# Performance work log

Measured on AMD Instinct MI355X. Metric: run time of the kernel, lower is better.

The kernel has to match this reference:

```python
import math
import jax
import jax.numpy as jnp
from jax import lax
import numpy as np

D_MODEL = 1024
BATCH = 8
SEQ = 2048
DEPTH = 1
DEC_BATCH = 128
DEC_SEQ = 8

RWKV_WIDTH = D_MODEL // 2
RWKV_HEAD = 64
RWKV_HEADS = RWKV_WIDTH // RWKV_HEAD
RWKV_DECAY_LORA = 64
RWKV_A_LORA = 64
RWKV_GATE_LORA = 128
RWKV_LN_EPS = 1e-5 * RWKV_HEAD
GLA_HEADS = 4
GLA_KEY_WIDTH = D_MODEL // 4
GLA_VALUE_WIDTH = D_MODEL // 2
GLA_DK = GLA_KEY_WIDTH // GLA_HEADS
GLA_DV = GLA_VALUE_WIDTH // GLA_HEADS
GLA_GATE_LORA = 16
GLA_GATE_TEMP = 16.0
GLA_CHUNK = 32
FFN_HIDDEN = ((8 * D_MODEL // 3 + 127) // 128) * 128
CONV_WIDTH = 3
NORM_EPS = 1e-6
SHIFT_COLS = 3 * RWKV_WIDTH + RWKV_DECAY_LORA + RWKV_A_LORA + RWKV_GATE_LORA
GLA_COLS = 2 * GLA_KEY_WIDTH + 2 * GLA_VALUE_WIDTH + GLA_GATE_LORA
GATE_COLS = 2 * D_MODEL
IN_COLS = SHIFT_COLS + GLA_COLS + GATE_COLS


def _split(t, sizes):
    return jnp.split(t, [int(s) for s in np.cumsum(sizes)[:-1]], axis=-1)


def _rmsnorm(x, g):
    xf = x.astype(jnp.float32)
    y = xf * lax.rsqrt(jnp.mean(xf * xf, axis=-1, keepdims=True) + NORM_EPS)
    return (y * g.astype(jnp.float32)).astype(x.dtype)


def _rwkv7_recurrence(r, decay, k, v, a, b, S0):
    def step(S, inp):
        r_t, w_t, k_t, v_t, a_t, b_t = inp
        sa = jnp.einsum("bhvk,bhk->bhv", S, a_t)
        S = S * w_t[:, :, None, :] + sa[..., None] * b_t[:, :, None, :] + v_t[..., None] * k_t[:, :, None, :]
        return S, jnp.einsum("bhvk,bhk->bhv", S, r_t)
    xs = tuple(jnp.moveaxis(t.astype(jnp.float32), 1, 0) for t in (r, decay, k, v, a, b))
    S, o = lax.scan(step, S0.astype(jnp.float32), xs)
    return jnp.moveaxis(o, 0, 1), S


def _gla_chunked(q, k, v, log_a, S0):
    B, T, H, _ = q.shape
    dv = v.shape[-1]
    C = math.gcd(T, GLA_CHUNK)
    N = T // C

    def chunks(t):
        return jnp.moveaxis(t.astype(jnp.float32).reshape(B, N, C, H, t.shape[-1]), 1, 0)

    causal = jnp.tril(jnp.ones((C, C), dtype=bool))

    def step(S, inp):
        qc, kc, vc, gc = inp
        cum = jnp.cumsum(gc, axis=1)
        last = cum[:, -1]
        q_dec = qc * jnp.exp(cum)
        k_inv = kc * jnp.exp(-cum)
        scores = jnp.where(causal, jnp.einsum("bchd,bshd->bhcs", q_dec, k_inv), 0.0)
        o = jnp.einsum("bhcs,bshv->bchv", scores, vc) + jnp.einsum("bchd,bhdv->bchv", q_dec, S)
        k_end = kc * jnp.exp(last[:, None] - cum)
        S = jnp.exp(last)[..., None] * S + jnp.einsum("bshd,bshv->bhdv", k_end, vc)
        return S, o

    S, o = lax.scan(step, S0.astype(jnp.float32), (chunks(q), chunks(k), chunks(v), chunks(log_a)))
    return jnp.moveaxis(o, 0, 1).reshape(B, T, H, dv), S


def _mixer(h, shift_prev, wkv0, gla0, p, l):
    B, T, _ = h.shape
    f32 = jnp.float32
    proj = h @ p["w_in"][l]
    p_rw, p_gla, p_gate = _split(proj, [SHIFT_COLS, GLA_COLS, GATE_COLS])

    prev = jnp.concatenate([shift_prev[:, None].astype(p_rw.dtype), p_rw[:, :-1]], axis=1)
    xs = p_rw + (prev - p_rw) * p["mu_shift"][l]
    new_shift = p_rw[:, -1]
    r, k, v, lw, la, lg = _split(xs, [RWKV_WIDTH] * 3 + [RWKV_DECAY_LORA, RWKV_A_LORA, RWKV_GATE_LORA])
    w = -jax.nn.softplus(-(p["rwkv_w0"][l] + jnp.tanh(lw) @ p["rwkv_w2"][l]).astype(f32)) - 0.5
    decay = jnp.exp(-jnp.exp(w))
    a = jax.nn.sigmoid((p["rwkv_a0"][l] + la @ p["rwkv_a2"][l]).astype(f32))
    g = jax.nn.sigmoid(lg) @ p["rwkv_g2"][l]

    def heads(t):
        return t.reshape(B, T, RWKV_HEADS, RWKV_HEAD)

    rh = heads(r.astype(f32))
    vh = heads(v.astype(f32))
    ah = heads(a)
    kk = heads((k * p["rwkv_k_k"][l]).astype(f32))
    kk = kk / jnp.maximum(jnp.sqrt(jnp.sum(kk * kk, axis=-1, keepdims=True)), 1e-12)
    kh = heads(k.astype(f32) * (1.0 + (a - 1.0) * p["rwkv_k_a"][l].astype(f32)))
    o, wkv = _rwkv7_recurrence(rh, heads(decay), kh, vh, -kk, kk * ah, wkv0)
    mu = jnp.mean(o, axis=-1, keepdims=True)
    var = jnp.mean(jnp.square(o - mu), axis=-1, keepdims=True)
    o = ((o - mu) * lax.rsqrt(var + RWKV_LN_EPS)).reshape(B, T, RWKV_WIDTH)
    o = o * p["rwkv_ln_w"][l] + p["rwkv_ln_b"][l]
    bonus = jnp.sum(rh * kh * p["rwkv_r_k"][l].astype(f32), axis=-1, keepdims=True) * vh
    o = o + bonus.reshape(B, T, RWKV_WIDTH)
    y_a = (o.astype(h.dtype) * g) @ p["w_out_a"][l]

    q, kg, vg, lga, og = _split(p_gla, [GLA_KEY_WIDTH, GLA_KEY_WIDTH, GLA_VALUE_WIDTH, GLA_GATE_LORA, GLA_VALUE_WIDTH])
    log_a = jax.nn.log_sigmoid((lga @ p["gla_wg2"][l] + p["gla_bg"][l]).astype(f32)) / GLA_GATE_TEMP
    ob, gla_state = _gla_chunked(
        (q * GLA_DK ** -0.5).reshape(B, T, GLA_HEADS, GLA_DK),
        kg.reshape(B, T, GLA_HEADS, GLA_DK),
        vg.reshape(B, T, GLA_HEADS, GLA_DV),
        log_a.reshape(B, T, GLA_HEADS, GLA_DK),
        gla0)
    ob = ob * lax.rsqrt(jnp.mean(ob * ob, axis=-1, keepdims=True) + NORM_EPS) * p["gla_norm_w"][l]
    ob = ob.reshape(B, T, GLA_VALUE_WIDTH) * jax.nn.silu(og.astype(f32))
    y_b = ob.astype(h.dtype) @ p["w_out_b"][l]

    gate_a, gate_b = _split(p_gate, [D_MODEL, D_MODEL])
    merged = jax.nn.sigmoid(gate_a) * y_a + jax.nn.sigmoid(gate_b) * y_b
    return merged @ p["w_o"][l], new_shift, wkv.astype(wkv0.dtype), gla_state.astype(gla0.dtype)


def _conv_ffn(h, conv_prev, p, l):
    T = h.shape[1]
    u = h @ p["ffn_w_up"][l]
    ext = jnp.concatenate([conv_prev.astype(u.dtype), u], axis=1)
    w = p["ffn_conv_w"][l]
    c = p["ffn_conv_b"][l] + w[0] * ext[:, 0:T]
    for j in range(1, CONV_WIDTH):
        c = c + w[j] * ext[:, j:j + T]
    val, gate = _split(c, [FFN_HIDDEN, FFN_HIDDEN])
    y = (jax.nn.gelu(gate) * val) @ p["ffn_w_down"][l]
    return y, ext[:, -(CONV_WIDTH - 1):]


def _trunk(x, shift0, wkv0, gla0, conv0, p):
    s_shift, s_wkv, s_gla, s_conv = [], [], [], []
    for l in range(DEPTH):
        y, n_shift, n_wkv, n_gla = _mixer(_rmsnorm(x, p["norm_mix"][l]), shift0[l], wkv0[l], gla0[l], p, l)
        x = x + y
        y, n_conv = _conv_ffn(_rmsnorm(x, p["norm_ffn"][l]), conv0[l], p, l)
        x = x + y
        s_shift.append(n_shift)
        s_wkv.append(n_wkv)
        s_gla.append(n_gla)
        s_conv.append(n_conv)
    return (_rmsnorm(x, p["norm_final"]), jnp.stack(s_shift), jnp.stack(s_wkv),
            jnp.stack(s_gla), jnp.stack(s_conv))


def setup_inputs(seed: int = 0) -> dict:
    key = jax.random.key(seed)
    ks = iter(jax.random.split(key, 40))

    def nrm(shape, scale):
        return scale * jax.random.normal(next(ks), shape, jnp.float32)

    def unif(shape, lo, hi):
        return jax.random.uniform(next(ks), shape, jnp.float32, lo, hi)

    L = DEPTH
    F2 = 2 * FFN_HIDDEN
    return {
        "x_prompt": nrm((BATCH, SEQ, D_MODEL), 1.0),
        "x_sample": nrm((DEC_BATCH, DEC_SEQ, D_MODEL), 1.0),
        "state_rwkv_shift": nrm((L, DEC_BATCH, SHIFT_COLS), 1.0),
        "state_rwkv_wkv": nrm((L, DEC_BATCH, RWKV_HEADS, RWKV_HEAD, RWKV_HEAD), 0.3),
        "state_gla": nrm((L, DEC_BATCH, GLA_HEADS, GLA_DK, GLA_DV), 0.3),
        "state_ffn_conv": nrm((L, DEC_BATCH, CONV_WIDTH - 1, F2), 1.0),
        "norm_mix": 1.0 + nrm((L, D_MODEL), 0.05),
        "w_in": nrm((L, D_MODEL, IN_COLS), D_MODEL ** -0.5),
        "mu_shift": unif((L, SHIFT_COLS), 0.0, 1.0),
        "rwkv_w0": unif((L, RWKV_WIDTH), -4.0, 0.0),
        "rwkv_w2": nrm((L, RWKV_DECAY_LORA, RWKV_WIDTH), 0.5 * RWKV_DECAY_LORA ** -0.5),
        "rwkv_a0": nrm((L, RWKV_WIDTH), 0.1),
        "rwkv_a2": nrm((L, RWKV_A_LORA, RWKV_WIDTH), RWKV_A_LORA ** -0.5),
        "rwkv_g2": nrm((L, RWKV_GATE_LORA, RWKV_WIDTH), RWKV_GATE_LORA ** -0.5),
        "rwkv_k_k": 0.85 + nrm((L, RWKV_WIDTH), 0.05),
        "rwkv_k_a": 1.0 + nrm((L, RWKV_WIDTH), 0.05),
        "rwkv_r_k": nrm((L, RWKV_HEADS, RWKV_HEAD), 0.1),
        "rwkv_ln_w": 1.0 + nrm((L, RWKV_WIDTH), 0.05),
        "rwkv_ln_b": nrm((L, RWKV_WIDTH), 0.02),
        "gla_wg2": nrm((L, GLA_GATE_LORA, GLA_KEY_WIDTH), GLA_GATE_LORA ** -0.5),
        "gla_bg": 1.0 + nrm((L, GLA_KEY_WIDTH), 0.5),
        "gla_norm_w": 1.0 + nrm((L, GLA_DV), 0.05),
        "w_out_a": nrm((L, RWKV_WIDTH, D_MODEL), RWKV_WIDTH ** -0.5),
        "w_out_b": nrm((L, GLA_VALUE_WIDTH, D_MODEL), GLA_VALUE_WIDTH ** -0.5),
        "w_o": nrm((L, D_MODEL, D_MODEL), D_MODEL ** -0.5),
        "norm_ffn": 1.0 + nrm((L, D_MODEL), 0.05),
        "ffn_w_up": nrm((L, D_MODEL, F2), D_MODEL ** -0.5),
        "ffn_conv_w": nrm((L, CONV_WIDTH, F2), CONV_WIDTH ** -0.5),
        "ffn_conv_b": nrm((L, F2), 0.02),
        "ffn_w_down": nrm((L, FFN_HIDDEN, D_MODEL), FFN_HIDDEN ** -0.5),
        "norm_final": 1.0 + nrm((D_MODEL,), 0.05),
    }


def reference(x_prompt, x_sample, state_rwkv_shift, state_rwkv_wkv, state_gla, state_ffn_conv,
              norm_mix, w_in, mu_shift, rwkv_w0, rwkv_w2, rwkv_a0, rwkv_a2, rwkv_g2,
              rwkv_k_k, rwkv_k_a, rwkv_r_k, rwkv_ln_w, rwkv_ln_b, gla_wg2, gla_bg, gla_norm_w,
              w_out_a, w_out_b, w_o, norm_ffn, ffn_w_up, ffn_conv_w, ffn_conv_b, ffn_w_down,
              norm_final):
    params = dict(norm_mix=norm_mix, w_in=w_in, mu_shift=mu_shift, rwkv_w0=rwkv_w0,
                  rwkv_w2=rwkv_w2, rwkv_a0=rwkv_a0, rwkv_a2=rwkv_a2, rwkv_g2=rwkv_g2,
                  rwkv_k_k=rwkv_k_k, rwkv_k_a=rwkv_k_a, rwkv_r_k=rwkv_r_k, rwkv_ln_w=rwkv_ln_w,
                  rwkv_ln_b=rwkv_ln_b, gla_wg2=gla_wg2, gla_bg=gla_bg, gla_norm_w=gla_norm_w,
                  w_out_a=w_out_a, w_out_b=w_out_b, w_o=w_o, norm_ffn=norm_ffn,
                  ffn_w_up=ffn_w_up, ffn_conv_w=ffn_conv_w, ffn_conv_b=ffn_conv_b,
                  ffn_w_down=ffn_w_down, norm_final=norm_final)
    bp = x_prompt.shape[0]
    dt = x_prompt.dtype
    zero_shift = jnp.zeros((DEPTH, bp, SHIFT_COLS), dt)
    zero_wkv = jnp.zeros((DEPTH, bp, RWKV_HEADS, RWKV_HEAD, RWKV_HEAD), dt)
    zero_gla = jnp.zeros((DEPTH, bp, GLA_HEADS, GLA_DK, GLA_DV), dt)
    zero_conv = jnp.zeros((DEPTH, bp, CONV_WIDTH - 1, 2 * FFN_HIDDEN), dt)
    y_p, shift_p, wkv_p, gla_p, conv_p = _trunk(x_prompt, zero_shift, zero_wkv, zero_gla, zero_conv, params)
# ... rest of the reference not shown
```

## Files before the change

kernel.hip:

```cpp
#include <hip/hip_runtime.h>
#include <hip/hip_cooperative_groups.h>
#include <cstdio>
#include <cstdint>
namespace cg = cooperative_groups;
#define PHREP 0
namespace pg8 {
#define PG8_LAS __attribute__((address_space(3)))
typedef unsigned short bf16_t;
typedef short bf16x8 __attribute__((ext_vector_type(8)));
typedef float f32x4 __attribute__((ext_vector_type(4)));
typedef unsigned u32x4 __attribute__((ext_vector_type(4)));
constexpr int BM = 256, BK = 64, HALF = 128, HTB = HALF * BK * 2  , STAGE_BYTES = 8 * HTB, NXCD = 8, WGM = 8;

__host__ __device__ __forceinline__ int lds_byte(int r, int c) { const int st = (r >> 4) * 2 + (c >> 5), rr = r & 15, cc = c & 31, ob = rr * 64 + cc * 2; return st * 1024 + (ob ^ (((ob >> 9) & 1) << 5)); }
__host__ __device__ __forceinline__ void stage_rc(int b, int& R, int& C) { const int st = b / 1024, sb = b % 1024, swz = sb ^ (((sb >> 9) & 1) << 5); R = (st >> 1) * 16 + swz / 64; C = (st & 1) * 32 + (swz % 64) / 2; }
__host__ __device__ __forceinline__ int perm32(int rho) { const int n = rho >> 4, i = rho & 15; return 8 * (i >> 2) + 4 * n + (i & 3); }

struct Unit { int pm, pn; };
struct Gemm { const bf16_t* A; const bf16_t* Bt; int M, N, K, lda; };

struct StaticOrder {
    int nM, nN, nwg, G, c;
    int limit;
    __host__ __device__ void init(int M, int N, int G_, int c_) { nM = M / BM; nN = N / BM; nwg = nM * nN; G = G_; c = c_; limit = nwg; }
// ... 282 lines not shown
            __builtin_amdgcn_fence(__ATOMIC_ACQUIRE, "agent");
            asm volatile("s_waitcnt vmcnt(0)" ::: "memory");
        }
    }
    __syncthreads();
}


struct EpiProj {
    static constexpr bool PERM = true, AFTER_DRAIN = false;
    bf16_t *prw, *pgla, *pgate; float *shift_p, *shift_s;
    __device__ __forceinline__ void operator()(const f32x4 (&acc)[2][2][4][2], const Unit& u, int wr, int wc, int fr, int fq) const {
        asm volatile("" : "+v"(fr), "+v"(fq));
        bf16_t* base; int ld, colt;
        if (u.pn < 7) { base = prw; ld = NPRW; colt = u.pn * 256; } else if (u.pn < 14) { base = pgla; ld = NPGLA; colt = (u.pn - 7) * 256; } else { base = pgate; ld = NGATE; colt = (u.pn - 14) * 256; }
        const int row0 = u.pm * 256 + wr * 64 + fr, col0 = colt + wc * 32 + 8 * fq;
#pragma unroll
        for (int ai = 0; ai < 2; ++ai)
#pragma unroll
            for (int m = 0; m < 4; ++m) {
                const int r = row0 + ai * 128 + m * 16; bf16_t* rowp = base + (size_t)r * ld + col0;
#pragma unroll
                for (int bj = 0; bj < 2; ++bj) { const f32x4 v0 = acc[ai][bj][m][0], v1 = acc[ai][bj][m][1]; u32x4 w; w.x = pk2(v0[0], v0[1]); w.y = pk2(v0[2], v0[3]); w.z = pk2(v1[0], v1[1]); w.w = pk2(v1[2], v1[3]); *(u32x4*)(rowp + bj * 128) = w; }
            }
    }
};
template <bool FIRST> struct EpiGate {
    static constexpr bool PERM = true, AFTER_DRAIN = false;
    bf16_t* merged; const bf16_t* gate;
    __device__ __forceinline__ void operator()(const f32x4 (&acc)[2][2][4][2], const Unit& u, int wr, int wc, int fr, int fq) const {
        asm volatile("" : "+v"(fr), "+v"(fq));
        const int row0 = u.pm * 256 + wr * 64 + fr, col0 = u.pn * 256 + wc * 32 + 8 * fq;
#pragma unroll
        for (int ai = 0; ai < 2; ++ai)
#pragma unroll
            for (int m = 0; m < 4; ++m) { const int r = row0 + ai * 128 + m * 16;
#pragma unroll
                for (int bj = 0; bj < 2; ++bj) { const int c = col0 + bj * 128; float g[8], v[8]; ld8bf(gate + (size_t)r * NGATE + c, g);
                    const f32x4 v0 = acc[ai][bj][m][0], v1 = acc[ai][bj][m][1];
#pragma unroll
                    for (int i = 0; i < 4; ++i) { v[i] = v0[i] * fsigmoid(g[i]); v[4 + i] = v1[i] * fsigmoid(g[4 + i]); }
                    if (!FIRST) { float p[8]; ld8bf(merged + (size_t)r * DM + c, p);
#pragma unroll
                        for (int i = 0; i < 8; ++i) v[i] += p[i]; }
                    *(u32x4*)(merged + (size_t)r * DM + c) = pack8(v); } }
    }
};
struct EpiX1 {
    static constexpr bool PERM = true, AFTER_DRAIN = false;
    const float *xp, *xs; float* x1; bf16_t* x1b; float* rowss;
    __device__ __forceinline__ void operator()(const f32x4 (&acc)[2][2][4][2], const Unit& u, int wr, int wc, int fr, int fq) const {
        asm volatile("" : "+v"(fr), "+v"(fq));
        const int row0 = u.pm * 256 + wr * 64 + fr, col0 = u.pn * 256 + wc * 32 + 8 * fq;
#pragma unroll
        for (int ai = 0; ai < 2; ++ai)
#pragma unroll
            for (int m = 0; m < 4; ++m) { const int r = row0 + ai * 128 + m * 16; const float* xr = (r < MP ? xp + (size_t)r * DM : xs + (size_t)(r - MP) * DM); float ssq = 0.f;
#pragma unroll
                for (int bj = 0; bj < 2; ++bj) { const int c = col0 + bj * 128; float v[8]; ld8f(xr + c, v);
#pragma unroll
                    for (int i = 0; i < 4; ++i) { v[i] += acc[ai][bj][m][0][i]; v[4 + i] += acc[ai][bj][m][1][i]; }
#pragma unroll
                    for (int i = 0; i < 8; ++i) ssq += v[i] * v[i];
                    float* o = x1 + (size_t)r * DM + c; *(f32x4*)o = (f32x4){v[0], v[1], v[2], v[3]}; *(f32x4*)(o + 4) = (f32x4){v[4], v[5], v[6], v[7]};
                    *(u32x4*)(x1b + (size_t)r * DM + c) = pack8(v); }
                ssq += __shfl_xor(ssq, 16); ssq += __shfl_xor(ssq, 32);
                if (fq == 0) atomicAdd(rowss + r, ssq); }
    }
};
struct EpiX2 {
    static constexpr bool PERM = true, AFTER_DRAIN = false;
    float* x; float* xd;
    __device__ __forceinline__ void operator()(const f32x4 (&acc)[2][2][4][2], const Unit& u, int wr, int wc, int fr, int fq) const {
        asm volatile("" : "+v"(fr), "+v"(fq));
        const int row0 = u.pm * 256 + wr * 64 + fr, col0 = u.pn * 256 + wc * 32 + 8 * fq;
#pragma unroll
        for (int ai = 0; ai < 2; ++ai)
#pragma unroll
            for (int m = 0; m < 4; ++m) { const int r = row0 + ai * 128 + m * 16;
#pragma unroll
                for (int bj = 0; bj < 2; ++bj) { const size_t off = (size_t)r * DM + col0 + bj * 128; const float* o = x + off; float* od = xd + off; const f32x4 a = *(const f32x4*)o, b = *(const f32x4*)(o + 4); *(f32x4*)od = a + acc[ai][bj][m][0]; *(f32x4*)(od + 4) = b + acc[ai][bj][m][1]; } }
    }
};
__device__ __forceinline__ float gelu_gate(float g, float v) { const float t = g * (1.f + 0.044715f * g * g) * 1.5957691216057308f; return g * fsigmoid(t) * v; }
struct EpiU {
    static constexpr bool PERM = true, AFTER_DRAIN = false;
    const float* rowss; bf16_t *U, *uh; float *conv_p, *conv_s;
    __device__ __forceinline__ void operator()(const f32x4 (&acc)[2][2][4][2], const Unit& u, int wr, int wc, int fr, int fq) const {
        asm volatile("" : "+v"(fr), "+v"(fq));
        const int row0 = u.pm * 256 + wr * 64 + fr, col0 = u.pn * 256 + wc * 32 + 8 * fq;
#pragma unroll
        for (int ai = 0; ai < 2; ++ai)
#pragma unroll
            for (int m = 0; m < 4; ++m) { const int r = row0 + ai * 128 + m * 16; const float rs = rsqrtf(rowss[r] * (1.f / DM) + NORM_EPS);
#pragma unroll
                for (int bj = 0; bj < 2; ++bj) { const int c = col0 + bj * 128; const f32x4 v0 = acc[ai][bj][m][0] * rs, v1 = acc[ai][bj][m][1] * rs;
                    u32x4 w; w.x = pk2(v0[0], v0[1]); w.y = pk2(v0[2], v0[3]); w.z = pk2(v1[0], v1[1]); w.w = pk2(v1[2], v1[3]);
                    *(u32x4*)(U + (size_t)r * F2 + c) = w;
                    if (m == 3 && fr >= 14 && r < MP) { *(u32x4*)(uh + ((size_t)(r >> 6) * 2 + (fr - 14)) * F2 + c) = w;
                        if ((r & 2047) >= 2046) { float* cp = conv_p + ((size_t)(r >> 11) * 2 + (fr - 14)) * F2 + c; *(f32x4*)cp = v0; *(f32x4*)(cp + 4) = v1; } }
                    if (r >= MP && (fr & 7) >= 6) { float* cp = conv_s + ((size_t)((r - MP) >> 3) * 2 + ((fr & 7) - 6)) * F2 + c; *(f32x4*)cp = v0; *(f32x4*)(cp + 4) = v1; } } }
    }
};

struct EpiAct {
    static constexpr bool PERM = true, AFTER_DRAIN = false;
    const float *rowss, *convw, *convb; bf16_t *act, *uh, *us; float *conv_p, *conv_s; LAS float* ringbase;
    __device__ __forceinline__ void operator()(const f32x4 (&acc)[2][2][4][2], const Unit& u, int wr_, int wc_, int fr_, int fq_) const {
        int wr = wr_, wc = wc_, fr = fr_, fq = fq_;
        asm volatile("" : "+v"(fr), "+v"(fq)); asm volatile("" : "+s"(wr), "+s"(wc));
        const bool sample = u.pm >= 64;
        const int jc0 = u.pn * 128 + wc * 32 + 8 * fq;
        LAS float* ring = ringbase + (wr * 4 + wc) * 512;
#pragma unroll
// ... 344 lines not shown
            run += fsoftplus(-z) * 0.0625f; cum[tb + j] = run; }
    }
    __syncthreads();
    WT[wave * 64 + c] = run;
    __syncthreads();
    float after = 0.f, tot = 0.f;
#pragma unroll
    for (int w2 = 0; w2 < 8; ++w2) { const float tw = WT[w2 * 64 + c]; tot += tw; after += (w2 > wave) ? tw : 0.f; }
#pragma unroll
    for (int tb = 0; tb < 32; tb += 16) {
        bf16_t rk[16]; unsigned rv[16];
#pragma unroll
        for (int j = 0; j < 16; ++j) { const bf16_t* p = PGLA + (size_t)(row0 + tb + j) * NPGLA; rk[j] = p[256 + 64 * hh + c]; rv[j] = *(const unsigned*)(p + 512 + 128 * hh + 2 * lane); }
#pragma unroll
        for (int j = 0; j < 16; ++j) { const int t = tb + j;
            KHT[c * GP + 32 * wave + t] = (bf16_t)f2bf(bf2f(rk[j]) * __expf(-(after + (run - cum[t]))));
            VT[(2 * lane) * GP + 32 * wave + t] = (bf16_t)(rv[j] & 0xffffu); VT[(2 * lane + 1) * GP + 32 * wave + t] = (bf16_t)(rv[j] >> 16); }
    }
    __syncthreads();
    f32x4 acc[4];
#pragma unroll
    for (int kt = 0; kt < 4; ++kt) acc[kt] = (f32x4){0.f, 0.f, 0.f, 0.f};
#pragma unroll
    for (int ks = 0; ks < 8; ++ks) { const bf16x8 bv = *(const LAS bf16x8*)(VT + (16 * wave + l15) * GP + 32 * ks + 8 * q);
#pragma unroll
        for (int kt = 0; kt < 4; ++kt) { const bf16x8 av = *(const LAS bf16x8*)(KHT + (16 * kt + l15) * GP + 32 * ks + 8 * q); acc[kt] = MFMA32(av, bv, acc[kt]); } }
    float* dst = (float*)(A.ws + OFF_GL) + (size_t)ig * 8192 + 16 * wave + l15;
#pragma unroll
    for (int kt = 0; kt < 4; ++kt)
#pragma unroll
        for (int i = 0; i < 4; ++i) dst[(16 * kt + 4 * q + i) * 128] = acc[kt][i];
    if (wave == 7) ((float*)(A.ws + OFF_GG))[ig * 64 + lane] = __expf(-tot);
}
constexpr int G2_QT = 0, G2_KT = 36864, G2_V = 73728, G2_HT = 139264, G2_WT = 157696;
__device__ __forceinline__ void gla_pass2_item(const Args& A, LAS unsigned char* lds, int wave, int lane_in, int b, int hh, int cc, int seq) {
    int lane = lane_in; asm volatile("" : "+v"(lane));
    const bf16_t* PGLA = (const bf16_t*)(A.ws + OFF_PGLA);
    LAS bf16_t *QT = (LAS bf16_t*)(lds + G2_QT), *KT = (LAS bf16_t*)(lds + G2_KT), *VV = (LAS bf16_t*)(lds + G2_V), *HT = (LAS bf16_t*)(lds + G2_HT); LAS float* WT = (LAS float*)(lds + G2_WT);
    const int c = lane, l15 = lane & 15, q = lane >> 4, rowc = b * 2048 + cc * 256, row0 = rowc + 32 * wave;
    f32x4 H[4];
#pragma unroll
    for (int kt = 0; kt < 4; ++kt) H[kt] = (f32x4){0.f, 0.f, 0.f, 0.f};
    for (int j = 0; j < cc; ++j) { const float* Lj = (const float*)(A.ws + OFF_GL) + (size_t)(seq * 7 + j) * 8192; const float* Gj = (const float*)(A.ws + OFF_GG) + (seq * 7 + j) * 64;
#pragma unroll
        for (int kt = 0; kt < 4; ++kt)
#pragma unroll
            for (int i = 0; i < 4; ++i) H[kt][i] = Gj[16 * kt + 4 * q + i] * H[kt][i] + Lj[(16 * kt + 4 * q + i) * 128 + 16 * wave + l15]; }
    float wgt[16]; const float bgc = A.in[IN_BG][64 * hh + c];
#pragma unroll
    for (int j = 0; j < 16; ++j) wgt[j] = A.in[IN_WG2][j * 256 + 64 * hh + c];
    float cum[32]; float run = 0.f;
#pragma unroll
    for (int tb = 0; tb < 32; tb += 8) {
        u32x4 g0[8], g1[8];
#pragma unroll
        for (int j = 0; j < 8; ++j) { const bf16_t* p = PGLA + (size_t)(row0 + tb + j) * NPGLA; g0[j] = *(const u32x4*)(p + 1024); g1[j] = *(const u32x4*)(p + 1032); }
#pragma unroll
        for (int j = 0; j < 8; ++j) { float lga[16], t8[8];
            unpack8(g0[j], t8);
#pragma unroll
            for (int i = 0; i < 8; ++i) lga[i] = t8[i];
            unpack8(g1[j], t8);
#pragma unroll
            for (int i = 0; i < 8; ++i) lga[8 + i] = t8[i];
            float z = bgc;
#pragma unroll
            for (int i = 0; i < 16; ++i) z += lga[i] * wgt[i];
            run += fsoftplus(-z) * 0.0625f; cum[tb + j] = run; }
    }
    __syncthreads();
    WT[wave * 64 + c] = run;
#pragma unroll
    for (int kt = 0; kt < 4; ++kt) { u32x2 w; w.x = pk2(H[kt][0], H[kt][1]); w.y = pk2(H[kt][2], H[kt][3]); *(LAS u32x2*)(HT + (16 * wave + l15) * 72 + 16 * kt + 4 * q) = w; }
    __syncthreads();
    float before = 0.f;
#pragma unroll
    for (int w2 = 0; w2 < 8; ++w2) { const float tw = WT[w2 * 64 + c]; before += (w2 < wave) ? tw : 0.f; }
#pragma unroll
    for (int tb = 0; tb < 32; tb += 16) {
        bf16_t rq[16], rk[16]; unsigned rv[16];
#pragma unroll
        for (int j = 0; j < 16; ++j) { const bf16_t* p = PGLA + (size_t)(row0 + tb + j) * NPGLA; rq[j] = p[64 * hh + c]; rk[j] = p[256 + 64 * hh + c]; rv[j] = *(const unsigned*)(p + 512 + 128 * hh + 2 * lane); }
#pragma unroll
        for (int j = 0; j < 16; ++j) { const int t = tb + j; const float cg = fminf(before + cum[t], 80.f);
            const unsigned w01 = pk2(bf2f(rq[j]) * 0.125f * __expf(-cg), bf2f(rk[j]) * __expf(cg));
            QT[(32 * wave + t) * 72 + c] = (bf16_t)(w01 & 0xffffu); KT[(32 * wave + t) * 72 + c] = (bf16_t)(w01 >> 16);
            *(LAS unsigned*)(VV + (32 * wave + t) * 128 + 2 * lane) = rv[j]; }
    }
    __syncthreads();
    bf16_t* OUTP = (bf16_t*)((unsigned char*)A.out + OUTB_OGL) + 128 * hh + l15;
#pragma unroll 1
    for (int half = 0; half < 2; ++half) {
        const int tt = half ? 15 - wave : wave;
        const bf16x8 aq0 = *(const LAS bf16x8*)(QT + (16 * tt + l15) * 72 + 8 * q), aq1 = *(const LAS bf16x8*)(QT + (16 * tt + l15) * 72 + 32 + 8 * q);
        f32x4 O[8];
#pragma unroll
        for (int vt = 0; vt < 8; ++vt) { const LAS bf16_t* hp = HT + (16 * vt + l15) * 72 + 8 * q; O[vt] = MFMA32(aq0, *(const LAS bf16x8*)hp, ((f32x4){0.f, 0.f, 0.f, 0.f})); O[vt] = MFMA32(aq1, *(const LAS bf16x8*)(hp + 32), O[vt]); }
        for (int st = 0; st <= tt; ++st) {
            const LAS bf16_t* kp = KT + (16 * st + l15) * 72 + 8 * q;
            f32x4 ST = MFMA32(*(const LAS bf16x8*)kp, aq0, ((f32x4){0.f, 0.f, 0.f, 0.f})); ST = MFMA32(*(const LAS bf16x8*)(kp + 32), aq1, ST);
            if (st == tt) ST = maskc(ST, q, l15, true, true);
            const bf16x4 pa = bf4(ST);
#pragma unroll
            for (int vt = 0; vt < 8; ++vt) { const LAS bf16_t* vp = VV + (16 * st + 4 * q) * 128 + 16 * vt + l15; u32x2 w; w.x = (unsigned)vp[0] | ((unsigned)vp[128] << 16); w.y = (unsigned)vp[256] | ((unsigned)vp[384] << 16);
                O[vt] = MFMA16(pa, __builtin_bit_cast(bf16x4, w), O[vt]); }
        }
#pragma unroll
        for (int vt = 0; vt < 8; ++vt)
#pragma unroll
            for (int i = 0; i < 4; ++i) OUTP[(size_t)(rowc + 16 * tt + 4 * q + i) * 512 + 16 * vt] = (bf16_t)f2bf(O[vt][i]);
    }
    if (cc == 7) {
#pragma unroll 1
        for (int st = 0; st < 16; ++st) { const LAS bf16_t* vp = VV + (16 * st + 4 * q) * 128 + 16 * wave + l15; u32x2 wv; wv.x = (unsigned)vp[0] | ((unsigned)vp[128] << 16); wv.y = (unsigned)vp[256] | ((unsigned)vp[384] << 16);
#pragma unroll
            for (int kt = 0; kt < 4; ++kt) { const LAS bf16_t* kp = KT + (16 * st + 4 * q) * 72 + 16 * kt + l15; u32x2 wk; wk.x = (unsigned)kp[0] | ((unsigned)kp[72] << 16); wk.y = (unsigned)kp[144] | ((unsigned)kp[216] << 16);
                H[kt] = MFMA16(__builtin_bit_cast(bf16x4, wk), __builtin_bit_cast(bf16x4, wv), H[kt]); } }
        float* o = A.out + OUT_GLA_P + (((size_t)b * 4 + hh) * 64) * 128 + 16 * wave + l15;
#pragma unroll
        for (int kt = 0; kt < 4; ++kt)
#pragma unroll
            for (int i = 0; i < 4; ++i) { const int k = 16 * kt + 4 * q + i; float tk = 0.f;
#pragma unroll
                for (int w2 = 0; w2 < 8; ++w2) tk += WT[w2 * 64 + k];
                o[(size_t)k * 128] = __expf(-tk) * H[kt][i]; }
    }
}
__device__ __forceinline__ void p2x_scan1(const Args& A, LAS unsigned char* lds, int wave, int lane) {
    const int l15 = lane & 15, q = lane >> 4;
    for (int it = blockIdx.x; it < 448 + 224; it += gridDim.x) {
        f32x4 H[4]; float cumtot = 0.f;
        if (it < 448) {
            const int seq = it / 7, cc = it - seq * 7, b = seq >> 3, hh = seq & 7; const bool isT = wave >= 4; const int sl = wave & 3;
#pragma unroll
            for (int kt = 0; kt < 4; ++kt)
#pragma unroll
                for (int i = 0; i < 4; ++i) H[kt][i] = (isT && (16 * kt + 4 * q + i == 16 * sl + l15)) ? 1.f : 0.f;
            scan_block<false, 8>(A, lds, lane, wave, b * 2048 + cc * 256, 16, 16, cc == 0 ? 1 : 0, 0, hh, sl, !isT, false, H, cumtot);
            float* dst = (float*)(A.ws + OFF_RLT) + (size_t)it * 8192 + (isT ? 4096 : 0) + 16 * sl + l15;
#pragma unroll
            for (int kt = 0; kt < 4; ++kt)
#pragma unroll
                for (int i = 0; i < 4; ++i) dst[(16 * kt + 4 * q + i) * 64] = H[kt][i];
        } else {
            const int ig = it - 448, seq = ig / 7, cc = ig - seq * 7, b = seq >> 2, hh = seq & 3;
            gla_pass1_item(A, lds, wave, lane, b, hh, cc, ig);
        }
    }
    __syncthreads();
}
__device__ __forceinline__ void p2y_scan2(const Args& A, LAS unsigned char* lds, int wave, int lane) {
    const int l15 = lane & 15, q = lane >> 4;
    for (int bi = blockIdx.x; bi < 256 + 256 + 512 + 512; bi += gridDim.x) {
        f32x4 H[4]; float cumtot = 0.f;
#pragma unroll
        for (int kt = 0; kt < 4; ++kt) H[kt] = (f32x4){0.f, 0.f, 0.f, 0.f};
        if (bi < 256) {
            const int item = 2 * bi + (wave >> 2), sl = wave & 3, cc = item & 7, seq = item >> 3, b = seq >> 3, hh = seq & 7;
            for (int j = 0; j < cc; ++j) {
                const float* Lj = (const float*)(A.ws + OFF_RLT) + (size_t)(seq * 7 + j) * 8192; const float* Tj = Lj + 4096;
                const bf16x8 hb0 = hfrag(H[0], H[1]), hb1 = hfrag(H[2], H[3]);
#pragma unroll
                for (int kt = 0; kt < 4; ++kt) {
                    f32x4 acc;
#pragma unroll
                    for (int i = 0; i < 4; ++i) acc[i] = Lj[(16 * kt + 4 * q + i) * 64 + 16 * sl + l15];
                    const float* tr = Tj + (16 * kt + l15) * 64 + 4 * q;
                    const f32x4 t0 = *(const f32x4*)tr, t1 = *(const f32x4*)(tr + 16), t2 = *(const f32x4*)(tr + 32), t3 = *(const f32x4*)(tr + 48);
                    acc = MFMA32(hfrag(t0, t1), hb0, acc); acc = MFMA32(hfrag(t2, t3), hb1, acc);
                    H[kt] = acc;
                }
            }
            scan_block<false, 4>(A, lds + (wave >> 2) * GL_BYTES, lane, wave & 3, b * 2048 + cc * 256, 16, 16, cc == 0 ? 1 : 0, 0, hh, sl, true, true, H, cumtot);
            if (cc == 7) { float* o = A.out + OUT_WKV_P + (((size_t)b * 8 + hh) * 64 + 16 * sl + l15) * 64 + 4 * q;
#pragma unroll
                for (int kt = 0; kt < 4; ++kt) *(f32x4*)(o + 16 * kt) = H[kt]; }
        } else if (bi < 512) {
            const int item = bi - 256, cc = item & 7, seq = item >> 3, b = seq >> 2, hh = seq & 3;
            gla_pass2_item(A, lds, wave, lane, b, hh, cc, seq);
            __syncthreads();
        } else if (bi < 1024) {
            const int item = 2 * (bi - 512) + (wave >> 2), sl = wave & 3, hh = item & 7, b = item >> 3;
            const float* st = A.in[IN_ST_WKV] + (((size_t)b * 8 + hh) * 64 + 16 * sl + l15) * 64 + 4 * q;
#pragma unroll
            for (int kt = 0; kt < 4; ++kt) H[kt] = *(const f32x4*)(st + 16 * kt);
            scan_block<false, 4>(A, lds + (wave >> 2) * GL_BYTES, lane, wave & 3, MP + b * 8, 1, 8, 2, b, hh, sl, true, true, H, cumtot);
            float* o = A.out + OUT_WKV_S + (((size_t)b * 8 + hh) * 64 + 16 * sl + l15) * 64 + 4 * q;
#pragma unroll
            for (int kt = 0; kt < 4; ++kt) *(f32x4*)(o + 16 * kt) = H[kt];
        } else {
            const int item = bi - 1024, sl = wave, hh = item & 3, b = item >> 2;
            const float* st = A.in[IN_ST_GLA] + (((size_t)b * 4 + hh) * 64) * 128 + 16 * sl + l15;
#pragma unroll
            for (int kt = 0; kt < 4; ++kt)
#pragma unroll
                for (int i = 0; i < 4; ++i) H[kt][i] = st[(size_t)(16 * kt + 4 * q + i) * 128];
            scan_block<true, 8>(A, lds, lane, wave, MP + b * 8, 1, 8, 0, b, hh, sl, true, true, H, cumtot);
            float* o = A.out + OUT_GLA_S + (((size_t)b * 4 + hh) * 64) * 128 + 16 * sl + l15;
#pragma unroll
            for (int kt = 0; kt < 4; ++kt)
#pragma unroll
                for (int i = 0; i < 4; ++i) o[(size_t)(16 * kt + 4 * q + i) * 128] = H[kt][i];
        }
    }
}
__device__ __forceinline__ void p2c_mix(const Args& A, int r, int col0, u32x4 rcur, u32x4 rprev, float (&xs)[8]) {
    float cur[8], prev[8]; unpack8(rcur, cur);
    const bool first = (r < MP) ? ((r & 2047) == 0) : (((r - MP) & 7) == 0);
    if (!first) unpack8(rprev, prev);
    else if (r < MP) {
#pragma unroll
        for (int i = 0; i < 8; ++i) prev[i] = 0.f;
    } else ld8f(A.in[IN_ST_SHIFT] + (size_t)((r - MP) >> 3) * 1792 + col0, prev);
// ... 104 lines not shown
            res[i] = gelu_gate(gg, v); }
        *(u32x4*)(ACT + (size_t)orow * FF + jc) = pack8(res);
    }
}
__device__ __forceinline__ void p8_final(const Args& A, int gw, int NGW, int lane, float* dst) {
    const float* gf = A.in[IN_NORM_FINAL];
    for (int m = gw; m < M; m += 2 * NGW) {
        const int m2 = m + NGW; const bool has2 = m2 < M;
        const f32x4* xr = (const f32x4*)(A.out + (size_t)m * DM) + lane; const f32x4* xr2 = (const f32x4*)(A.out + (size_t)(has2 ? m2 : m) * DM) + lane; f32x4 v[4], w[4]; float s = 0.f, s2 = 0.f;
#pragma unroll
        for (int j = 0; j < 4; ++j) { v[j] = xr[64 * j]; w[j] = xr2[64 * j]; }
#pragma unroll
        for (int j = 0; j < 4; ++j) { s += (v[j].x * v[j].x + v[j].y * v[j].y) + (v[j].z * v[j].z + v[j].w * v[j].w); s2 += (w[j].x * w[j].x + w[j].y * w[j].y) + (w[j].z * w[j].z + w[j].w * w[j].w); }
        const float rstd = rsqrtf(wave_allsum(s) * (1.f / DM) + NORM_EPS), rstd2 = rsqrtf(wave_allsum(s2) * (1.f / DM) + NORM_EPS);
#pragma unroll
        for (int j = 0; j < 4; ++j) { const f32x4 g = *((const f32x4*)gf + lane + 64 * j); ((f32x4*)(dst + (size_t)m * DM) + lane)[64 * j] = v[j] * rstd * g; if (has2) ((f32x4*)(dst + (size_t)m2 * DM) + lane)[64 * j] = w[j] * rstd2 * g; }
    }
}

#ifndef PHMASK
#define PHMASK 0xFFFF
#endif
#ifndef PHREP
#define PHREP 0
#endif
#define PH(k) for (int rep_ = 0; rep_ < ((((PHMASK) >> (k)) & 1) ? ((((PHREP) >> (k)) & 1) ? 2 : 1) : 0); ++rep_)
__global__ void __launch_bounds__(NTHREADS, 2) fwd_megakernel(Args A) {
    extern __shared__ __attribute__((aligned(16))) unsigned char lds_raw[];
    LAS unsigned char* lds = (LAS unsigned char*)lds_raw;
    cg::grid_group grid = cg::this_grid();
    const int tid = threadIdx.x, lane = tid & 63, wave = __builtin_amdgcn_readfirstlane(tid >> 6);
    const int G = gridDim.x, gw = blockIdx.x * NWAVES + wave, NGW = G * NWAVES;
    unsigned char* ws = A.ws;
    if (tid < 4) ((LAS unsigned*)(lds + LDS_BYTES - 16))[tid] = 0u;
    __syncthreads();
    const XcdBarrier xbar = xcd_barrier_post((unsigned*)(ws + OFF_BAR), (volatile LAS unsigned*)(lds + LDS_BYTES - 16));
#define GSYNC() xcd_barrier(xbar)
    PH(0) p0_prologue(A, lds, gw, NGW, wave, lane);
    if (A.ws == nullptr) grid.sync();
    GSYNC();
    PH(1) { pg8::Gemm g{(const bf16_t*)((unsigned char*)A.out + OUTB_H), (const bf16_t*)(ws + OFF_WIN), M, NIN, 1024, 1024}; pg8::StaticOrder S; S.init(M, NIN, G, (int)blockIdx.x);
      EpiProj E{(bf16_t*)(ws + OFF_PRW), (bf16_t*)(ws + OFF_PGLA), (bf16_t*)(ws + OFF_PGATE), A.out + OUT_SHIFT_P, A.out + OUT_SHIFT_S};
      pg8::gemm_phase<EpiProj, pg8::StaticOrder, true, true>(lds, g, S, E); }
    GSYNC();
    PH(2) p2a_lora(A, gw, NGW, lane);
    GSYNC();
    PH(3) p2x_scan1(A, lds, wave, lane);
    GSYNC();
    PH(11) p2y_scan2(A, lds, wave, lane);
    GSYNC();
#ifdef SHADOW_P2C
    p2c_post(A, gw, NGW, lane, true);
#endif
    PH(4) p2c_post(A, gw, NGW, lane, false);
    GSYNC();
    PH(5) { pg8::StaticOrder S; S.init(M, 1024, G, (int)blockIdx.x); S.limit = __builtin_amdgcn_readfirstlane((S.nwg / G) * G);
      { pg8::Gemm g{(const bf16_t*)((unsigned char*)A.out + OUTB_ORW), (const bf16_t*)(ws + OFF_WOA), M, 1024, 512, 512};
        EpiGate<true> E{(bf16_t*)(ws + OFF_MERGED), (const bf16_t*)(ws + OFF_PGATE)};
        pg8::gemm_phase<EpiGate<true>, pg8::StaticOrder, true, true>(lds, g, S, E);
        tail_gemm(lds, (const bf16_t*)((unsigned char*)A.out + OUTB_ORW), 512, (const bf16_t*)(ws + OFF_WOA), 512, S, wave, lane, TfGate{true, (bf16_t*)(ws + OFF_MERGED), (const bf16_t*)(ws + OFF_PGATE)}); }
      { pg8::Gemm g{(const bf16_t*)((unsigned char*)A.out + OUTB_OGL), (const bf16_t*)(ws + OFF_WOB), M, 1024, 512, 512};
        EpiGate<false> E{(bf16_t*)(ws + OFF_MERGED), (const bf16_t*)(ws + OFF_PGATE) + 1024};
        pg8::gemm_phase<EpiGate<false>, pg8::StaticOrder, true, true>(lds, g, S, E);
        tail_gemm(lds, (const bf16_t*)((unsigned char*)A.out + OUTB_OGL), 512, (const bf16_t*)(ws + OFF_WOB), 512, S, wave, lane, TfGate{false, (bf16_t*)(ws + OFF_MERGED), (const bf16_t*)(ws + OFF_PGATE) + 1024}); } }
    GSYNC();
    PH(6) { pg8::Gemm g{(const bf16_t*)(ws + OFF_MERGED), (const bf16_t*)(ws + OFF_WO), M, 1024, 1024, 1024}; pg8::StaticOrder S; S.init(M, 1024, G, (int)blockIdx.x); S.limit = __builtin_amdgcn_readfirstlane((S.nwg / G) * G);
#ifdef SHADOW_G3
      float* rss = (rep_ == 0) ? (float*)(ws + OFF_ROWSS + 256 * 1024) : (float*)(ws + OFF_ROWSS);
#else
      float* rss = (float*)(ws + OFF_ROWSS);
#endif
      EpiX1 E{A.in[IN_XP], A.in[IN_XS], A.out, (bf16_t*)(ws + OFF_X1B), rss};
      pg8::gemm_phase<EpiX1, pg8::StaticOrder, true, true>(lds, g, S, E);
      tail_gemm(lds, (const bf16_t*)(ws + OFF_MERGED), 1024, (const bf16_t*)(ws + OFF_WO), 1024, S, wave, lane, TfX1{A.in[IN_XP], A.in[IN_XS], A.out, (bf16_t*)(ws + OFF_X1B), rss}); }
    GSYNC();
    PH(7) { pg8::Gemm g{(const bf16_t*)(ws + OFF_X1B), (const bf16_t*)(ws + OFF_WUP), M, F2, 1024, 1024}; pg8::StaticOrder S; S.init(M, F2, G, (int)blockIdx.x);
      EpiAct E{(const float*)(ws + OFF_ROWSS), A.in[IN_CONVW], A.in[IN_CONVB], (bf16_t*)(ws + OFF_ACT), (bf16_t*)(ws + OFF_UH), (bf16_t*)(ws + OFF_US), A.out + OUT_CONV_P, A.out + OUT_CONV_S, (LAS float*)(lds + 131072)};
      pg8::gemm_phase<EpiAct, pg8::StaticOrder, true, true>(lds, g, S, E); }
    __syncthreads(); if (tid < 4) ((LAS unsigned*)(lds + LDS_BYTES - 16))[tid] = 0u; __syncthreads();
    GSYNC();
    PH(8) pfix_act(A, blockIdx.x * NTHREADS + tid, G * NTHREADS);
    GSYNC();
    PH(9) { pg8::Gemm g{(const bf16_t*)(ws + OFF_ACT), (const bf16_t*)(ws + OFF_WDN), M, 1024, FF, FF}; pg8::StaticOrder S; S.init(M, 1024, G, (int)blockIdx.x); S.limit = __builtin_amdgcn_readfirstlane((S.nwg / G) * G);
#ifdef SHADOW_G5
      float* xd = (rep_ == 0) ? (float*)(ws + 129 * MiB) : A.out;
#else
      float* xd = A.out;
#endif
      EpiX2 E{A.out, xd};
      pg8::gemm_phase<EpiX2, pg8::StaticOrder, true, true>(lds, g, S, E);
      tail_gemm(lds, (const bf16_t*)(ws + OFF_ACT), FF, (const bf16_t*)(ws + OFF_WDN), FF, S, wave, lane, TfX2{A.out, xd}); }
    GSYNC();
#ifdef P8_SHADOW
    p8_final(A, gw, NGW, lane, (float*)(ws + OFF_U));
#endif
    PH(10) p8_final(A, gw, NGW, lane, A.out);
#ifdef EXTRA_SYNCS
    for (int i_ = 0; i_ < EXTRA_SYNCS; ++i_) GSYNC();
#endif
}

extern "C" void kernel_launch(void* const* d_in, const int* in_sizes, int n_in, void* d_out, int out_size, void* d_ws, size_t ws_size, hipStream_t stream) {
    static int grid = 0;
    if (grid == 0) {
        int dev = 0, cus = 0, per_cu = 0;
        if (n_in != 31 || ws_size < 256 * MiB) { fprintf(stderr, "kernel_launch: unexpected n_in %d / ws_size %zu\n", n_in, ws_size); grid = -1; return; }
        (void)hipGetDevice(&dev); (void)hipDeviceGetAttribute(&cus, hipDeviceAttributeMultiprocessorCount, dev);
        if (hipFuncSetAttribute((const void*)fwd_megakernel, hipFuncAttributeMaxDynamicSharedMemorySize, LDS_BYTES) != hipSuccess) { fprintf(stderr, "kernel_launch: hipFuncSetAttribute failed\n"); grid = -1; return; }
        if (hipOccupancyMaxActiveBlocksPerMultiprocessor(&per_cu, (const void*)fwd_megakernel, NTHREADS, LDS_BYTES) != hipSuccess || per_cu < 1) { fprintf(stderr, "kernel_launch: occupancy query failed (%d)\n", per_cu); (void)hipGetLastError(); grid = -1; return; }
        grid = cus * 1;
    }
    if (grid < 0) return;
// ... 9 lines not shown
```

Before: 1.232 ms.

## Batch epilogue loads ahead of math and route GLA pass-2 through shared scan block

The gate, X1 and X2 GEMM epilogues now issue all global loads for a row block before any arithmetic, so memory latency overlaps instead of being serialized per fragment. The dedicated GLA pass-2 routine is removed and replaced by the generic scan_block path with inter-chunk state accumulation. The barrier scratch slot in LDS moves to offset 131072, which overlaps the EpiAct LDS scratch region. Batching the loads raises register pressure, and the scan_block substitution may change the GLA cost.

```diff
diff --git a/kernel.hip b/kernel.hip
--- a/kernel.hip
+++ b/kernel.hip
@@ -338,18 +338,24 @@
         asm volatile("" : "+v"(fr), "+v"(fq));
         const int row0 = u.pm * 256 + wr * 64 + fr, col0 = u.pn * 256 + wc * 32 + 8 * fq;
 #pragma unroll
-        for (int ai = 0; ai < 2; ++ai)
-#pragma unroll
-            for (int m = 0; m < 4; ++m) { const int r = row0 + ai * 128 + m * 16;
-#pragma unroll
-                for (int bj = 0; bj < 2; ++bj) { const int c = col0 + bj * 128; float g[8], v[8]; ld8bf(gate + (size_t)r * NGATE + c, g);
+        for (int ai = 0; ai < 2; ++ai) {
+            u32x4 gr[4][2], pr[4][2];
+#pragma unroll
+            for (int m = 0; m < 4; ++m)
+#pragma unroll
+                for (int bj = 0; bj < 2; ++bj) { const size_t r = (size_t)(row0 + ai * 128 + m * 16); const int c = col0 + bj * 128; gr[m][bj] = *(const u32x4*)(gate + r * NGATE + c); if (!FIRST) pr[m][bj] = *(const u32x4*)(merged + r * DM + c); }
+#pragma unroll
+            for (int m = 0; m < 4; ++m)
+#pragma unroll
+                for (int bj = 0; bj < 2; ++bj) { const size_t r = (size_t)(row0 + ai * 128 + m * 16); const int c = col0 + bj * 128; float g[8], v[8]; unpack8(gr[m][bj], g);
                     const f32x4 v0 = acc[ai][bj][m][0], v1 = acc[ai][bj][m][1];
 #pragma unroll
                     for (int i = 0; i < 4; ++i) { v[i] = v0[i] * fsigmoid(g[i]); v[4 + i] = v1[i] * fsigmoid(g[4 + i]); }
-                    if (!FIRST) { float p[8]; ld8bf(merged + (size_t)r * DM + c, p);
+                    if (!FIRST) { float p[8]; unpack8(pr[m][bj], p);
 #pragma unroll
                         for (int i = 0; i < 8; ++i) v[i] += p[i]; }
-                    *(u32x4*)(merged + (size_t)r * DM + c) = pack8(v); } }
+                    *(u32x4*)(merged + r * DM + c) = pack8(v); }
+        }
     }
 };
 struct EpiX1 {
@@ -359,19 +365,22 @@
         asm volatile("" : "+v"(fr), "+v"(fq));
         const int row0 = u.pm * 256 + wr * 64 + fr, col0 = u.pn * 256 + wc * 32 + 8 * fq;
 #pragma unroll
-        for (int ai = 0; ai < 2; ++ai)
-#pragma unroll
-            for (int m = 0; m < 4; ++m) { const int r = row0 + ai * 128 + m * 16; const float* xr = (r < MP ? xp + (size_t)r * DM : xs + (size_t)(r - MP) * DM); float ssq = 0.f;
-#pragma unroll
-                for (int bj = 0; bj < 2; ++bj) { const int c = col0 + bj * 128; float v[8]; ld8f(xr + c, v);
-#pragma unroll
-                    for (int i = 0; i < 4; ++i) { v[i] += acc[ai][bj][m][0][i]; v[4 + i] += acc[ai][bj][m][1][i]; }
-#pragma unroll
-                    for (int i = 0; i < 8; ++i) ssq += v[i] * v[i];
-                    float* o = x1 + (size_t)r * DM + c; *(f32x4*)o = (f32x4){v[0], v[1], v[2], v[3]}; *(f32x4*)(o + 4) = (f32x4){v[4], v[5], v[6], v[7]};
-                    *(u32x4*)(x1b + (size_t)r * DM + c) = pack8(v); }
+        for (int ai = 0; ai < 2; ++ai) {
+            f32x4 xa[4][2][2];
+#pragma unroll
+            for (int m = 0; m < 4; ++m) { const int r = row0 + ai * 128 + m * 16; const float* xr = (r < MP ? xp + (size_t)r * DM : xs + (size_t)(r - MP) * DM);
+#pragma unroll
+                for (int bj = 0; bj < 2; ++bj) { xa[m][bj][0] = *(const f32x4*)(xr + col0 + bj * 128); xa[m][bj][1] = *(const f32x4*)(xr + col0 + bj * 128 + 4); } }
+#pragma unroll
+            for (int m = 0; m < 4; ++m) { const int r = row0 + ai * 128 + m * 16; float ssq = 0.f;
+#pragma unroll
+                for (int bj = 0; bj < 2; ++bj) { const int c = col0 + bj * 128; const f32x4 a = xa[m][bj][0] + acc[ai][bj][m][0], b = xa[m][bj][1] + acc[ai][bj][m][1];
+                    ssq += (a[0] * a[0] + a[1] * a[1]) + (a[2] * a[2] + a[3] * a[3]) + (b[0] * b[0] + b[1] * b[1]) + (b[2] * b[2] + b[3] * b[3]);
+                    float* o = x1 + (size_t)r * DM + c; *(f32x4*)o = a; *(f32x4*)(o + 4) = b;
+                    u32x4 w; w.x = pk2(a[0], a[1]); w.y = pk2(a[2], a[3]); w.z = pk2(b[0], b[1]); w.w = pk2(b[2], b[3]); *(u32x4*)(x1b + (size_t)r * DM + c) = w; }
                 ssq += __shfl_xor(ssq, 16); ssq += __shfl_xor(ssq, 32);
                 if (fq == 0) atomicAdd(rowss + r, ssq); }
+        }
     }
 };
 struct EpiX2 {
@@ -381,11 +390,17 @@
         asm volatile("" : "+v"(fr), "+v"(fq));
         const int row0 = u.pm * 256 + wr * 64 + fr, col0 = u.pn * 256 + wc * 32 + 8 * fq;
 #pragma unroll
-        for (int ai = 0; ai < 2; ++ai)
-#pragma unroll
-            for (int m = 0; m < 4; ++m) { const int r = row0 + ai * 128 + m * 16;
-#pragma unroll
-                for (int bj = 0; bj < 2; ++bj) { const size_t off = (size_t)r * DM + col0 + bj * 128; const float* o = x + off; float* od = xd + off; const f32x4 a = *(const f32x4*)o, b = *(const f32x4*)(o + 4); *(f32x4*)od = a + acc[ai][bj][m][0]; *(f32x4*)(od + 4) = b + acc[ai][bj][m][1]; } }
+        for (int ai = 0; ai < 2; ++ai) {
+            f32x4 xa[4][2][2];
+#pragma unroll
+            for (int m = 0; m < 4; ++m)
+#pragma unroll
+                for (int bj = 0; bj < 2; ++bj) { const float* o = x + (size_t)(row0 + ai * 128 + m * 16) * DM + col0 + bj * 128; xa[m][bj][0] = *(const f32x4*)o; xa[m][bj][1] = *(const f32x4*)(o + 4); }
+#pragma unroll
+            for (int m = 0; m < 4; ++m)
+#pragma unroll
+                for (int bj = 0; bj < 2; ++bj) { float* o = xd + (size_t)(row0 + ai * 128 + m * 16) * DM + col0 + bj * 128; *(f32x4*)o = xa[m][bj][0] + acc[ai][bj][m][0]; *(f32x4*)(o + 4) = xa[m][bj][1] + acc[ai][bj][m][1]; }
+        }
     }
 };
 __device__ __forceinline__ float gelu_gate(float g, float v) { const float t = g * (1.f + 0.044715f * g * g) * 1.5957691216057308f; return g * fsigmoid(t) * v; }
@@ -796,100 +811,6 @@
         for (int i = 0; i < 4; ++i) dst[(16 * kt + 4 * q + i) * 128] = acc[kt][i];
     if (wave == 7) ((float*)(A.ws + OFF_GG))[ig * 64 + lane] = __expf(-tot);
 }
-constexpr int G2_QT = 0, G2_KT = 36864, G2_V = 73728, G2_HT = 139264, G2_WT = 157696;
-__device__ __forceinline__ void gla_pass2_item(const Args& A, LAS unsigned char* lds, int wave, int lane_in, int b, int hh, int cc, int seq) {
-    int lane = lane_in; asm volatile("" : "+v"(lane));
-    const bf16_t* PGLA = (const bf16_t*)(A.ws + OFF_PGLA);
-    LAS bf16_t *QT = (LAS bf16_t*)(lds + G2_QT), *KT = (LAS bf16_t*)(lds + G2_KT), *VV = (LAS bf16_t*)(lds + G2_V), *HT = (LAS bf16_t*)(lds + G2_HT); LAS float* WT = (LAS float*)(lds + G2_WT);
-    const int c = lane, l15 = lane & 15, q = lane >> 4, rowc = b * 2048 + cc * 256, row0 = rowc + 32 * wave;
-    f32x4 H[4];
-#pragma unroll
-    for (int kt = 0; kt < 4; ++kt) H[kt] = (f32x4){0.f, 0.f, 0.f, 0.f};
-    for (int j = 0; j < cc; ++j) { const float* Lj = (const float*)(A.ws + OFF_GL) + (size_t)(seq * 7 + j) * 8192; const float* Gj = (const float*)(A.ws + OFF_GG) + (seq * 7 + j) * 64;
-#pragma unroll
-        for (int kt = 0; kt < 4; ++kt)
-#pragma unroll
-            for (int i = 0; i < 4; ++i) H[kt][i] = Gj[16 * kt + 4 * q + i] * H[kt][i] + Lj[(16 * kt + 4 * q + i) * 128 + 16 * wave + l15]; }
-    float wgt[16]; const float bgc = A.in[IN_BG][64 * hh + c];
-#pragma unroll
-    for (int j = 0; j < 16; ++j) wgt[j] = A.in[IN_WG2][j * 256 + 64 * hh + c];
-    float cum[32]; float run = 0.f;
-#pragma unroll
-    for (int tb = 0; tb < 32; tb += 8) {
-        u32x4 g0[8], g1[8];
-#pragma unroll
-        for (int j = 0; j < 8; ++j) { const bf16_t* p = PGLA + (size_t)(row0 + tb + j) * NPGLA; g0[j] = *(const u32x4*)(p + 1024); g1[j] = *(const u32x4*)(p + 1032); }
-#pragma unroll
-        for (int j = 0; j < 8; ++j) { float lga[16], t8[8];
-            unpack8(g0[j], t8);
-#pragma unroll
-            for (int i = 0; i < 8; ++i) lga[i] = t8[i];
-            unpack8(g1[j], t8);
-#pragma unroll
-            for (int i = 0; i < 8; ++i) lga[8 + i] = t8[i];
-            float z = bgc;
-#pragma unroll
-            for (int i = 0; i < 16; ++i) z += lga[i] * wgt[i];
-            run += fsoftplus(-z) * 0.0625f; cum[tb + j] = run; }
-    }
-    __syncthreads();
-    WT[wave * 64 + c] = run;
-#pragma unroll
-    for (int kt = 0; kt < 4; ++kt) { u32x2 w; w.x = pk2(H[kt][0], H[kt][1]); w.y = pk2(H[kt][2], H[kt][3]); *(LAS u32x2*)(HT + (16 * wave + l15) * 72 + 16 * kt + 4 * q) = w; }
-    __syncthreads();
-    float before = 0.f;
-#pragma unroll
-    for (int w2 = 0; w2 < 8; ++w2) { const float tw = WT[w2 * 64 + c]; before += (w2 < wave) ? tw : 0.f; }
-#pragma unroll
-    for (int tb = 0; tb < 32; tb += 16) {
-        bf16_t rq[16], rk[16]; unsigned rv[16];
-#pragma unroll
-        for (int j = 0; j < 16; ++j) { const bf16_t* p = PGLA + (size_t)(row0 + tb + j) * NPGLA; rq[j] = p[64 * hh + c]; rk[j] = p[256 + 64 * hh + c]; rv[j] = *(const unsigned*)(p + 512 + 128 * hh + 2 * lane); }
-#pragma unroll
-        for (int j = 0; j < 16; ++j) { const int t = tb + j; const float cg = fminf(before + cum[t], 80.f);
-            const unsigned w01 = pk2(bf2f(rq[j]) * 0.125f * __expf(-cg), bf2f(rk[j]) * __expf(cg));
-            QT[(32 * wave + t) * 72 + c] = (bf16_t)(w01 & 0xffffu); KT[(32 * wave + t) * 72 + c] = (bf16_t)(w01 >> 16);
-            *(LAS unsigned*)(VV + (32 * wave + t) * 128 + 2 * lane) = rv[j]; }
-    }
-    __syncthreads();
-    bf16_t* OUTP = (bf16_t*)((unsigned char*)A.out + OUTB_OGL) + 128 * hh + l15;
-#pragma unroll 1
-    for (int half = 0; half < 2; ++half) {
-        const int tt = half ? 15 - wave : wave;
-        const bf16x8 aq0 = *(const LAS bf16x8*)(QT + (16 * tt + l15) * 72 + 8 * q), aq1 = *(const LAS bf16x8*)(QT + (16 * tt + l15) * 72 + 32 + 8 * q);
-        f32x4 O[8];
-#pragma unroll
-        for (int vt = 0; vt < 8; ++vt) { const LAS bf16_t* hp = HT + (16 * vt + l15) * 72 + 8 * q; O[vt] = MFMA32(aq0, *(const LAS bf16x8*)hp, ((f32x4){0.f, 0.f, 0.f, 0.f})); O[vt] = MFMA32(aq1, *(const LAS bf16x8*)(hp + 32), O[vt]); }
-        for (int st = 0; st <= tt; ++st) {
-            const LAS bf16_t* kp = KT + (16 * st + l15) * 72 + 8 * q;
-            f32x4 ST = MFMA32(*(const LAS bf16x8*)kp, aq0, ((f32x4){0.f, 0.f, 0.f, 0.f})); ST = MFMA32(*(const LAS bf16x8*)(kp + 32), aq1, ST);
-            if (st == tt) ST = maskc(ST, q, l15, true, true);
-            const bf16x4 pa = bf4(ST);
-#pragma unroll
-            for (int vt = 0; vt < 8; ++vt) { const LAS bf16_t* vp = VV + (16 * st + 4 * q) * 128 + 16 * vt + l15; u32x2 w; w.x = (unsigned)vp[0] | ((unsigned)vp[128] << 16); w.y = (unsigned)vp[256] | ((unsigned)vp[384] << 16);
-                O[vt] = MFMA16(pa, __builtin_bit_cast(bf16x4, w), O[vt]); }
-        }
-#pragma unroll
-        for (int vt = 0; vt < 8; ++vt)
-#pragma unroll
-            for (int i = 0; i < 4; ++i) OUTP[(size_t)(rowc + 16 * tt + 4 * q + i) * 512 + 16 * vt] = (bf16_t)f2bf(O[vt][i]);
-    }
-    if (cc == 7) {
-#pragma unroll 1
-        for (int st = 0; st < 16; ++st) { const LAS bf16_t* vp = VV + (16 * st + 4 * q) * 128 + 16 * wave + l15; u32x2 wv; wv.x = (unsigned)vp[0] | ((unsigned)vp[128] << 16); wv.y = (unsigned)vp[256] | ((unsigned)vp[384] << 16);
-#pragma unroll
-            for (int kt = 0; kt < 4; ++kt) { const LAS bf16_t* kp = KT + (16 * st + 4 * q) * 72 + 16 * kt + l15; u32x2 wk; wk.x = (unsigned)kp[0] | ((unsigned)kp[72] << 16); wk.y = (unsigned)kp[144] | ((unsigned)kp[216] << 16);
-                H[kt] = MFMA16(__builtin_bit_cast(bf16x4, wk), __builtin_bit_cast(bf16x4, wv), H[kt]); } }
-        float* o = A.out + OUT_GLA_P + (((size_t)b * 4 + hh) * 64) * 128 + 16 * wave + l15;
-#pragma unroll
-        for (int kt = 0; kt < 4; ++kt)
-#pragma unroll
-            for (int i = 0; i < 4; ++i) { const int k = 16 * kt + 4 * q + i; float tk = 0.f;
-#pragma unroll
-                for (int w2 = 0; w2 < 8; ++w2) tk += WT[w2 * 64 + k];
-                o[(size_t)k * 128] = __expf(-tk) * H[kt][i]; }
-    }
-}
 __device__ __forceinline__ void p2x_scan1(const Args& A, LAS unsigned char* lds, int wave, int lane) {
     const int l15 = lane & 15, q = lane >> 4;
     for (int it = blockIdx.x; it < 448 + 224; it += gridDim.x) {
@@ -940,9 +861,20 @@
 #pragma unroll
                 for (int kt = 0; kt < 4; ++kt) *(f32x4*)(o + 16 * kt) = H[kt]; }
         } else if (bi < 512) {
-            const int item = bi - 256, cc = item & 7, seq = item >> 3, b = seq >> 2, hh = seq & 3;
-            gla_pass2_item(A, lds, wave, lane, b, hh, cc, seq);
-            __syncthreads();
+            const int item = bi - 256, sl = wave, cc = item & 7, seq = item >> 3, b = seq >> 2, hh = seq & 3;
+            for (int j = 0; j < cc; ++j) {
+                const float* Lj = (const float*)(A.ws + OFF_GL) + (size_t)(seq * 7 + j) * 8192; const float* Gj = (const float*)(A.ws + OFF_GG) + (seq * 7 + j) * 64;
+#pragma unroll
+                for (int kt = 0; kt < 4; ++kt)
+#pragma unroll
+                    for (int i = 0; i < 4; ++i) H[kt][i] = Gj[16 * kt + 4 * q + i] * H[kt][i] + Lj[(16 * kt + 4 * q + i) * 128 + 16 * sl + l15];
+            }
+            scan_block<true, 8>(A, lds, lane, wave, b * 2048 + cc * 256, 16, 16, 0, 0, hh, sl, true, true, H, cumtot);
+            if (cc == 7) { float* o = A.out + OUT_GLA_P + (((size_t)b * 4 + hh) * 64) * 128 + 16 * sl + l15;
+#pragma unroll
+                for (int kt = 0; kt < 4; ++kt)
+#pragma unroll
+                    for (int i = 0; i < 4; ++i) o[(size_t)(16 * kt + 4 * q + i) * 128] = H[kt][i]; }
         } else if (bi < 1024) {
             const int item = 2 * (bi - 512) + (wave >> 2), sl = wave & 3, hh = item & 7, b = item >> 3;
             const float* st = A.in[IN_ST_WKV] + (((size_t)b * 8 + hh) * 64 + 16 * sl + l15) * 64 + 4 * q;
@@ -1113,9 +1045,9 @@
     const int tid = threadIdx.x, lane = tid & 63, wave = __builtin_amdgcn_readfirstlane(tid >> 6);
     const int G = gridDim.x, gw = blockIdx.x * NWAVES + wave, NGW = G * NWAVES;
     unsigned char* ws = A.ws;
-    if (tid < 4) ((LAS unsigned*)(lds + LDS_BYTES - 16))[tid] = 0u;
+    if (tid < 4) ((LAS unsigned*)(lds + 131072))[tid] = 0u;
     __syncthreads();
-    const XcdBarrier xbar = xcd_barrier_post((unsigned*)(ws + OFF_BAR), (volatile LAS unsigned*)(lds + LDS_BYTES - 16));
+    const XcdBarrier xbar = xcd_barrier_post((unsigned*)(ws + OFF_BAR), (volatile LAS unsigned*)(lds + 131072));
 #define GSYNC() xcd_barrier(xbar)
     PH(0) p0_prologue(A, lds, gw, NGW, wave, lane);
     if (A.ws == nullptr) grid.sync();
@@ -1158,7 +1090,7 @@
     PH(7) { pg8::Gemm g{(const bf16_t*)(ws + OFF_X1B), (const bf16_t*)(ws + OFF_WUP), M, F2, 1024, 1024}; pg8::StaticOrder S; S.init(M, F2, G, (int)blockIdx.x);
       EpiAct E{(const float*)(ws + OFF_ROWSS), A.in[IN_CONVW], A.in[IN_CONVB], (bf16_t*)(ws + OFF_ACT), (bf16_t*)(ws + OFF_UH), (bf16_t*)(ws + OFF_US), A.out + OUT_CONV_P, A.out + OUT_CONV_S, (LAS float*)(lds + 131072)};
       pg8::gemm_phase<EpiAct, pg8::StaticOrder, true, true>(lds, g, S, E); }
-    __syncthreads(); if (tid < 4) ((LAS unsigned*)(lds + LDS_BYTES - 16))[tid] = 0u; __syncthreads();
+    __syncthreads(); if (tid < 4) ((LAS unsigned*)(lds + 131072))[tid] = 0u; __syncthreads();
     GSYNC();
     PH(8) pfix_act(A, blockIdx.x * NTHREADS + tid, G * NTHREADS);
     GSYNC();
```

Result: no change. 1.225 ms (-0.6%).
